# Optimization experiments

Measured on AMD Instinct MI355X. Metric: run time of the kernel, lower is better.

## Reference

```python
"""Two layers of a chunk-causal hybrid streaming encoder (parallel short-conv + multi-head latent attention mixers, Griffin-style gated merge, sandwich RMSNorm, SwiGLU FFN), run for two request groups with shared weights.

Inputs:
  x_prompt    (BATCH, SEQ, D_MODEL)          first SEQ frames of BATCH new streams (positions 0..SEQ-1)
  x_sample    (DEC_BATCH, DEC_SEQ, D_MODEL)  next DEC_SEQ frames of DEC_BATCH running streams (positions PAST_LEN..)
  state_conv  (DEPTH, DEC_BATCH, CONV_W-1, D_CONV)   last 2 rows of the gated conv input u = C * (W_in x)
  cache_ckv   (DEPTH, DEC_BATCH, PAST_LEN, KV_LORA)  normalised MLA compressed KV latent of the past frames
  cache_krope (DEPTH, DEC_BATCH, PAST_LEN, QK_ROPE)  decoupled rotary key (rotated) of the past frames
  weights stacked along a leading DEPTH axis.
Outputs (tuple):
  y_prompt           (BATCH, SEQ, D_MODEL)
  y_sample           (DEC_BATCH, DEC_SEQ, D_MODEL)
  new_conv_prompt    (DEPTH, BATCH, CONV_W-1, D_CONV)
  new_ckv_prompt     (DEPTH, BATCH, SEQ, KV_LORA)
  new_krope_prompt   (DEPTH, BATCH, SEQ, QK_ROPE)
  new_conv_sample    (DEPTH, DEC_BATCH, CONV_W-1, D_CONV)
  new_ckv_sample     (DEPTH, DEC_BATCH, DEC_SEQ, KV_LORA)
  new_krope_sample   (DEPTH, DEC_BATCH, DEC_SEQ, QK_ROPE)
"""
import jax, jax.numpy as jnp
from jax import lax

D_MODEL = 1024
BATCH = 16
SEQ = 2048
DEPTH = 2
DEC_BATCH = 8
DEC_SEQ = 32
PAST_LEN = 2048

CHUNK = 64
D_CONV = 1024
CONV_W = 3
N_HEADS = 16
QK_NOPE = 64
QK_ROPE = 32
V_HEAD = 64
Q_LORA = 384
KV_LORA = 256
D_FF = 2816
ROPE_THETA = 10000.0
EPS = 1e-6
Q_BLOCK = 128
ATTN_SCALE = (QK_NOPE + QK_ROPE) ** -0.5
NEG_INF = -1e30
D_IN = 3 * D_CONV + Q_LORA + KV_LORA + QK_ROPE + 2 * D_MODEL


def rmsnorm(x, g):
    xf = x.astype(jnp.float32)
    y = xf * lax.rsqrt(jnp.mean(xf * xf, axis=-1, keepdims=True) + EPS)
    return (y * g.astype(jnp.float32)).astype(x.dtype)


def apply_rope(x, pos):
    half = QK_ROPE // 2
    inv = ROPE_THETA ** (-jnp.arange(half, dtype=jnp.float32) / half)
    ang = pos.astype(jnp.float32)[:, None] * inv[None, :]
    cos = jnp.cos(ang)[None, :, None, :]
    sin = jnp.sin(ang)[None, :, None, :]
    xf = x.astype(jnp.float32)
    x1, x2 = xf[..., :half], xf[..., half:]
    return jnp.concatenate([x1 * cos - x2 * sin, x1 * sin + x2 * cos], axis=-1).astype(x.dtype)


def attend_block(q_nope, q_rope, q_pos, k_nope, k_rope, v, k_pos):
    s = (jnp.einsum('bqhn,bkhn->bhqk', q_nope, k_nope)
         + jnp.einsum('bqhr,bkr->bhqk', q_rope, k_rope))
    s = s.astype(jnp.float32) * ATTN_SCALE
    mask = (k_pos // CHUNK)[None, :] <= (q_pos // CHUNK)[:, None]
    s = jnp.where(mask[None, None], s, jnp.float32(NEG_INF))
    p = jax.nn.softmax(s, axis=-1).astype(v.dtype)
    return jnp.einsum('bhqk,bkhv->bqhv', p, v)


def mixer(h, pos, conv_hist, ckv_past, krope_past, k_pos, w_in, norm_q, norm_kv,
          w_uq, w_ukv, conv_w, w_conv_out, w_attn_out, w_merge):
    bsz, s_len, _ = h.shape
    proj = h @ w_in
    o1, o2, o3 = D_CONV, 2 * D_CONV, 3 * D_CONV
    o4 = o3 + Q_LORA
    o5 = o4 + KV_LORA
    o6 = o5 + QK_ROPE
    o7 = o6 + D_MODEL
    b_g, c_g, xin, q_lat, ckv, k_r, g_a, g_b = jnp.split(proj, [o1, o2, o3, o4, o5, o6, o7], axis=-1)

    u = c_g * xin
    u_ext = jnp.concatenate([conv_hist, u], axis=1)
    conv = (conv_w[0] * u_ext[:, 0:s_len] + conv_w[1] * u_ext[:, 1:s_len + 1]
            + conv_w[2] * u_ext[:, 2:s_len + 2])
    y_a = (b_g * conv) @ w_conv_out
    new_conv = u_ext[:, -(CONV_W - 1):]

    q = (rmsnorm(q_lat, norm_q) @ w_uq).reshape(bsz, s_len, N_HEADS, QK_NOPE + QK_ROPE)
    q_nope, q_rope = q[..., :QK_NOPE], apply_rope(q[..., QK_NOPE:], pos)
    c_new = rmsnorm(ckv, norm_kv)
    kr_new = apply_rope(k_r[:, :, None, :], pos)[:, :, 0]
    if ckv_past is None:
        c_all, kr_all = c_new, kr_new
    else:
        c_all = jnp.concatenate([ckv_past, c_new], axis=1)
        kr_all = jnp.concatenate([krope_past, kr_new], axis=1)
    n_keys = c_all.shape[1]
    kv = (c_all @ w_ukv).reshape(bsz, n_keys, N_HEADS, QK_NOPE + V_HEAD)
    k_nope, v = kv[..., :QK_NOPE], kv[..., QK_NOPE:]
    if ckv_past is None:
        n_blk = s_len // Q_BLOCK
        qn_b = jnp.moveaxis(q_nope.reshape(bsz, n_blk, Q_BLOCK, N_HEADS, QK_NOPE), 1, 0)
        qr_b = jnp.moveaxis(q_rope.reshape(bsz, n_blk, Q_BLOCK, N_HEADS, QK_ROPE), 1, 0)
        pos_b = pos.reshape(n_blk, Q_BLOCK)
        out = lax.map(lambda a: attend_block(a[0], a[1], a[2], k_nope, kr_all, v, k_pos),
                      (qn_b, qr_b, pos_b))
        attn = jnp.moveaxis(out, 0, 1).reshape(bsz, s_len, N_HEADS * V_HEAD)
    else:
        attn = attend_block(q_nope, q_rope, pos, k_nope, kr_all, v, k_pos).reshape(bsz, s_len, N_HEADS * V_HEAD)
    y_b = attn @ w_attn_out

    mixed = (jax.nn.sigmoid(g_a) * y_a + jax.nn.sigmoid(g_b) * y_b) @ w_merge
    return mixed, new_conv, c_new, kr_new


def layer(x, pos, k_pos, conv_hist, ckv_past, krope_past, w_in, norm_attn_pre, norm_attn_post,
          norm_q, norm_kv, w_uq, w_ukv, conv_w, w_conv_out, w_attn_out, w_merge,
          norm_ffn_pre, norm_ffn_post, w_gate_up, w_down):
    m, new_conv, c_new, kr_new = mixer(rmsnorm(x, norm_attn_pre), pos, conv_hist, ckv_past, krope_past,
                                       k_pos, w_in, norm_q, norm_kv, w_uq, w_ukv, conv_w,
                                       w_conv_out, w_attn_out, w_merge)
    x = x + rmsnorm(m, norm_attn_post)
    gu = rmsnorm(x, norm_ffn_pre) @ w_gate_up
    f = (jax.nn.silu(gu[..., :D_FF]) * gu[..., D_FF:]) @ w_down
    x = x + rmsnorm(f, norm_ffn_post)
    return x, new_conv, c_new, kr_new


def setup_inputs(seed: int = 0) -> dict:
    key = jax.random.key(seed)
    ks = jax.random.split(key, 24)
    f32 = jnp.float32

    def nrm(k, shape, scale):
        return jax.random.normal(k, shape, f32) * scale

    def gain(k, n):
        return 1.0 + 0.05 * jax.random.normal(k, (DEPTH, n), f32)

    return {
        "x_prompt": nrm(ks[0], (BATCH, SEQ, D_MODEL), 1.0),
        "x_sample": nrm(ks[1], (DEC_BATCH, DEC_SEQ, D_MODEL), 1.0),
        "state_conv": nrm(ks[2], (DEPTH, DEC_BATCH, CONV_W - 1, D_CONV), 1.0),
        "cache_ckv": nrm(ks[3], (DEPTH, DEC_BATCH, PAST_LEN, KV_LORA), 1.0),
        "cache_krope": nrm(ks[4], (DEPTH, DEC_BATCH, PAST_LEN, QK_ROPE), 1.0),
        "w_in": nrm(ks[5], (DEPTH, D_MODEL, D_IN), D_MODEL ** -0.5),
        "norm_attn_pre": gain(ks[6], D_MODEL),
        "norm_attn_post": gain(ks[7], D_MODEL),
        "norm_q": gain(ks[8], Q_LORA),
        "norm_kv": gain(ks[9], KV_LORA),
        "w_uq": nrm(ks[10], (DEPTH, Q_LORA, N_HEADS * (QK_NOPE + QK_ROPE)), Q_LORA ** -0.5),
        "w_ukv": nrm(ks[11], (DEPTH, KV_LORA, N_HEADS * (QK_NOPE + V_HEAD)), KV_LORA ** -0.5),
        "conv_w": nrm(ks[12], (DEPTH, CONV_W, D_CONV), CONV_W ** -0.5),
        "w_conv_out": nrm(ks[13], (DEPTH, D_CONV, D_MODEL), D_CONV ** -0.5),
        "w_attn_out": nrm(ks[14], (DEPTH, N_HEADS * V_HEAD, D_MODEL), (N_HEADS * V_HEAD) ** -0.5),
        "w_merge": nrm(ks[15], (DEPTH, D_MODEL, D_MODEL), D_MODEL ** -0.5),
        "norm_ffn_pre": gain(ks[16], D_MODEL),
        "norm_ffn_post": gain(ks[17], D_MODEL),
        "w_gate_up": nrm(ks[18], (DEPTH, D_MODEL, 2 * D_FF), D_MODEL ** -0.5),
        "w_down": nrm(ks[19], (DEPTH, D_FF, D_MODEL), D_FF ** -0.5),
    }


def reference(x_prompt, x_sample, state_conv, cache_ckv, cache_krope, w_in, norm_attn_pre,
              norm_attn_post, norm_q, norm_kv, w_uq, w_ukv, conv_w, w_conv_out, w_attn_out,
              w_merge, norm_ffn_pre, norm_ffn_post, w_gate_up, w_down):
    s_p = x_prompt.shape[1]
    s_s = x_sample.shape[1]
    past = cache_ckv.shape[2]
    pos_p = jnp.arange(s_p, dtype=jnp.int32)
    pos_s = past + jnp.arange(s_s, dtype=jnp.int32)
    kpos_s = jnp.arange(past + s_s, dtype=jnp.int32)
    hist_p = jnp.zeros((x_prompt.shape[0], CONV_W - 1, D_CONV), x_prompt.dtype)

    xp, xs = x_prompt, x_sample
    conv_p, ckv_p, kr_p, conv_s, ckv_s, kr_s = [], [], [], [], [], []
    for l in range(DEPTH):
        w = (w_in[l], norm_attn_pre[l], norm_attn_post[l], norm_q[l], norm_kv[l], w_uq[l], w_ukv[l],
             conv_w[l], w_conv_out[l], w_attn_out[l], w_merge[l], norm_ffn_pre[l], norm_ffn_post[l],
             w_gate_up[l], w_down[l])
        xp, nc, cn, kn = layer(xp, pos_p, pos_p, hist_p, None, None, *w)
        conv_p.append(nc); ckv_p.append(cn); kr_p.append(kn)
        xs, nc, cn, kn = layer(xs, pos_s, kpos_s, state_conv[l], cache_ckv[l], cache_krope[l], *w)
        conv_s.append(nc); ckv_s.append(cn); kr_s.append(kn)

    return (xp, xs, jnp.stack(conv_p), jnp.stack(ckv_p), jnp.stack(kr_p),
            jnp.stack(conv_s), jnp.stack(ckv_s), jnp.stack(kr_s))
```

## Files before the change

kernel.hip:

```cpp
#include <hip/hip_runtime.h>
#include <hip/hip_cooperative_groups.h>
#include <cstdio>
#include <cstdint>
namespace cg = cooperative_groups;
constexpr int NWAVES = 8;
constexpr int D = 1024, TP = 32768, TS = 256, T = TP + TS, SEQ = 2048, NB = 16, DB = 8, DSEQ = 32, PAST = 2048, SKEYS = PAST + DSEQ, KT = TP + DB * SKEYS;
constexpr int DIN = 5792, DINP = 5888, QL = 384, KVL = 256, RP = 32, DFF = 2816, NH = 16, LATP = 768;
constexpr int G0_ROWS = 16384, G1_ROWS = T - G0_ROWS, G1_KEYS = KT - G0_ROWS, VT_LD = 33024;
constexpr float EPS = 1e-6f;
constexpr float QSCALE = 0.10206207261596577f * 1.4426950408889634f;
static_assert(T % 256 == 0 && G1_ROWS % 256 == 0 && G1_KEYS % 256 == 0 && KT % 256 == 0 && G1_KEYS == VT_LD, "tiles");
constexpr size_t O_Y = 0, O_CONV_P = (size_t)T * D, O_CKV_P = O_CONV_P + 2 * NB * 2 * D, O_KR_P = O_CKV_P + (size_t)2 * TP * KVL, O_CONV_S = O_KR_P + (size_t)2 * TP * RP,
                 O_CKV_S = O_CONV_S + 2 * DB * 2 * D, O_KR_S = O_CKV_S + (size_t)2 * TS * KVL, O_END = O_KR_S + (size_t)2 * TS * RP;
static_assert(O_END == 52936704, "d_out size");
constexpr size_t MiB = 1u << 20, U1 = (size_t)T * D * 2;
constexpr size_t WS_RSA = 256 * 1024, WS_RSB = 512 * 1024;
constexpr size_t WS_ROPE = 1 * MiB, WS_W = 2 * MiB, WS_R0 = 40 * MiB, WS_R1 = WS_R0 + U1, WS_R2 = WS_R1 + U1, WS_R3 = WS_R2 + U1, WS_R6 = WS_R3 + 178 * MiB;
constexpr size_t WS_QLN = WS_R6, WS_CALL = WS_QLN + (size_t)T * QL * 2, WS_KR = WS_CALL + (size_t)KT * KVL * 2, WS_END = WS_KR + (size_t)KT * RP * 2;
constexpr size_t W_IN = 0, W_UQ = W_IN + (size_t)DINP * D, W_UK = W_UQ + (size_t)1536 * QL, W_UV = W_UK + (size_t)1024 * KVL, W_CONV = W_UV + (size_t)1024 * KVL,
                 W_ATTN = W_CONV + (size_t)D * D, W_MERGE = W_ATTN + (size_t)D * D, W_GU = W_MERGE + (size_t)D * D, W_DOWN = W_GU + (size_t)2 * DFF * D, W_END = W_DOWN + (size_t)D * DFF;
static_assert(WS_W + W_END * 2 <= WS_R0, "weights fit");
constexpr size_t WS_BG = WS_R3, WS_U = WS_R3 + U1, WS_LAT = WS_R3 + 2 * U1;
constexpr size_t WS_QN = WS_R3, WS_QR = WS_QN + (size_t)G1_ROWS * 1024 * 2, WS_KN = WS_QR + (size_t)G1_ROWS * 512 * 2, WS_VT = WS_KN + (size_t)G1_KEYS * 1024 * 2, WS_GEND = WS_VT + (size_t)1024 * VT_LD * 2;
static_assert(WS_GEND <= WS_R6 && WS_LAT + (size_t)T * LATP * 2 <= WS_R6 && WS_R3 + (size_t)T * DFF * 2 <= WS_R6, "R3 region");
// ... 96 lines not shown
                            v1[0] = bflo(y.z) + bflo(g.z) * v1[0]; v1[1] = bfhi(y.z) + bfhi(g.z) * v1[1]; v1[2] = bflo(y.w) + bflo(g.w) * v1[2]; v1[3] = bfhi(y.w) + bfhi(g.w) * v1[3];
                        }
                        u32x4e w; w.x = cvt_pk_bf16(v0[0], v0[1]); w.y = cvt_pk_bf16(v0[2], v0[3]); w.z = cvt_pk_bf16(v1[0], v1[1]); w.w = cvt_pk_bf16(v1[2], v1[3]);
                        *(u32x4e*)(base + off) = w;
                    }
                }
        }
    }
};
template <class Epi, class Sched, bool ALIGN_EPI = false, bool SP2 = false>
__device__ __forceinline__ void gemm_phase(PG8_LAS unsigned char* lds, const Gemm g, const Sched& S, const Epi& E) {
    int tid_ = threadIdx.x; asm volatile("" : "+v"(tid_));
    const int tid = tid_, wid = __builtin_amdgcn_readfirstlane(tid >> 6), lane = tid & 63, wr = wid >> 2, wc = wid & 3, fr = lane & 15, fq = lane >> 4;
    const int K = g.K, nt = K / BK;
    unsigned voffA[2], voffB[2];
#pragma unroll
    for (int i = 0; i < 2; ++i) { int R, C; stage_rc(tid * 16 + i * 8192, R, C); const int Rb = Epi::PERM ? ((R & ~31) + perm32(R & 31)) : R;
        voffA[i] = (unsigned)(R * K + C) * 2u; voffB[i] = (unsigned)(Rb * K + C) * 2u; }
    const size_t kstep = (size_t)(BK * 2);
    const size_t hstep = (size_t)HALF * K * 2;
    const size_t tstep = 2 * hstep;
    const unsigned ldsw = (unsigned)wid * 1024u;
    const int aoff = lds_byte(wr * 64 + fr, fq * 8), boff = lds_byte(wc * 32 + fr, fq * 8);
#define PG8_SA(b, h) (((b) * 2 + (h)) * HTB)
#define PG8_SB(b, h) ((4 + (b) * 2 + (h)) * HTB)
#define PG8_STAGE(bufoff, gbase, voff) do { _Pragma("unroll") for (int _i = 0; _i < 2; ++_i) \
        __builtin_amdgcn_global_load_lds((const unsigned*)((const char*)(gbase) + (voff)[_i]), (PG8_LAS unsigned*)(lds + (bufoff) + ldsw + _i * 8192), 16, 0, 0); } while (0)
#define PG8_LDA(dst, b, h) do { _Pragma("unroll") for (int m = 0; m < 4; ++m) _Pragma("unroll") for (int k = 0; k < 2; ++k) dst[m][k] = *(const PG8_LAS bf16x8*)(lds + PG8_SA(b, h) + aoff + m * 2048 + k * 1024); } while (0)
#define PG8_LDB(dst, b, h) do { _Pragma("unroll") for (int n = 0; n < 2; ++n) _Pragma("unroll") for (int k = 0; k < 2; ++k) dst[n][k] = *(const PG8_LAS bf16x8*)(lds + PG8_SB(b, h) + boff + n * 2048 + k * 1024); } while (0)
#define PG8_MMA(ai, bj, At, Bt) do { __builtin_amdgcn_s_setprio(1); _Pragma("unroll") for (int m = 0; m < 4; ++m) _Pragma("unroll") for (int n = 0; n < 2; ++n) _Pragma("unroll") for (int k = 0; k < 2; ++k) \
        acc[ai][bj][m][n] = __builtin_amdgcn_mfma_f32_16x16x32_bf16(Bt[n][k], At[m][k], acc[ai][bj][m][n], 0, 0, 0); __builtin_amdgcn_s_setprio(0); } while (0)
#define PG8_WAIT_V(n) asm volatile("s_waitcnt vmcnt(" #n ")" ::: "memory")
#define PG8_WAIT_L(n) asm volatile("s_waitcnt lgkmcnt(" #n ")" ::: "memory")
#define PG8_BAR __builtin_amdgcn_s_barrier()
#define PG8_SCHED __builtin_amdgcn_sched_barrier(0)
    Unit cur, nxt; int ui = 0;
    if (!S.next(0, cur)) return;
    f32x4 acc[2][2][4][2];
#pragma unroll
    for (int a = 0; a < 2; ++a)
#pragma unroll
        for (int b = 0; b < 2; ++b)
#pragma unroll
            for (int m = 0; m < 4; ++m)
#pragma unroll
                for (int n = 0; n < 2; ++n) acc[a][b][m][n] = (f32x4){0.f, 0.f, 0.f, 0.f};
    bf16x8 At[4][2], B0[2][2], B1[2][2];
    const char* cA = (const char*)g.A + (size_t)cur.pm * tstep; const char* cB = (const char*)g.Bt + (size_t)cur.pn * tstep;
    S.a_ready(cur);
    if constexpr (SP2) {
        PG8_STAGE(PG8_SB(0, 0), cB, voffB); PG8_STAGE(PG8_SB(0, 1), cB + hstep, voffB); PG8_STAGE(PG8_SA(0, 0), cA, voffA); PG8_STAGE(PG8_SA(0, 1), cA + hstep, voffA);
        if (wr == 1) PG8_BAR;
        PG8_WAIT_V(2); PG8_BAR;
        PG8_STAGE(PG8_SB(1, 0), cB + kstep, voffB); PG8_STAGE(PG8_SA(1, 0), cA + kstep, voffA); PG8_STAGE(PG8_SB(1, 1), cB + hstep + kstep, voffB);
        PG8_WAIT_V(6); PG8_BAR;
    } else {
        PG8_STAGE(PG8_SB(0, 0), cB, voffB); PG8_STAGE(PG8_SA(0, 0), cA, voffA); PG8_STAGE(PG8_SB(0, 1), cB + hstep, voffB); PG8_STAGE(PG8_SA(0, 1), cA + hstep, voffA);
        if (wr == 1) PG8_BAR;
        PG8_WAIT_V(4); PG8_BAR;
        PG8_STAGE(PG8_SB(1, 0), cB + kstep, voffB); PG8_STAGE(PG8_SA(1, 0), cA + kstep, voffA); PG8_STAGE(PG8_SB(1, 1), cB + hstep + kstep, voffB);
        PG8_WAIT_V(6); PG8_BAR;
    }
    for (;;) {
        const bool has_next = S.next(ui + 1, nxt);
        const char* nA = has_next ? (const char*)g.A + (size_t)nxt.pm * tstep : cA; const char* nB = has_next ? (const char*)g.Bt + (size_t)nxt.pn * tstep : cB;
        for (int t = 0; t < nt; t += 2) {
            const bool last = (t == nt - 2);
            const char* a1 = cA + (size_t)(t + 1) * kstep;
            const char* a2 = last ? nA : cA + (size_t)(t + 2) * kstep; const char* b2 = last ? nB : cB + (size_t)(t + 2) * kstep;
            const char* a3 = a2 + kstep; const char* b3 = b2 + kstep;
            if (last && has_next) S.a_ready(nxt);
            if constexpr (SP2) {
            PG8_LDB(B0, 0, 0); PG8_LDB(B1, 0, 1); PG8_SCHED; PG8_LDA(At, 0, 0); PG8_STAGE(PG8_SA(1, 1), a1 + hstep, voffA);
            PG8_WAIT_V(8); PG8_WAIT_L(0); PG8_BAR; PG8_MMA(0, 0, At, B0); PG8_MMA(0, 1, At, B1); PG8_BAR; PG8_SCHED;
            PG8_LDA(At, 0, 1); PG8_STAGE(PG8_SB(0, 0), b2, voffB); PG8_STAGE(PG8_SB(0, 1), b2 + hstep, voffB); PG8_STAGE(PG8_SA(0, 0), a2, voffA);
            PG8_WAIT_V(8); PG8_WAIT_L(0); PG8_BAR; PG8_MMA(1, 0, At, B0); PG8_MMA(1, 1, At, B1); PG8_BAR; PG8_SCHED;
            PG8_LDB(B0, 1, 0); PG8_LDB(B1, 1, 1); PG8_SCHED; PG8_LDA(At, 1, 0); PG8_STAGE(PG8_SA(0, 1), a2 + hstep, voffA);
            PG8_WAIT_V(8); PG8_WAIT_L(0); PG8_BAR; PG8_MMA(0, 0, At, B0); PG8_MMA(0, 1, At, B1); PG8_BAR; PG8_SCHED;
            PG8_LDA(At, 1, 1); PG8_STAGE(PG8_SB(1, 0), b3, voffB); PG8_STAGE(PG8_SB(1, 1), b3 + hstep, voffB); PG8_STAGE(PG8_SA(1, 0), a3, voffA);
            PG8_WAIT_V(8); PG8_WAIT_L(0); PG8_BAR; PG8_MMA(1, 0, At, B0); PG8_MMA(1, 1, At, B1); PG8_BAR; PG8_SCHED;
            } else {
            PG8_LDB(B0, 0, 0); PG8_SCHED; PG8_LDA(At, 0, 0); PG8_STAGE(PG8_SA(1, 1), a1 + hstep, voffA);
            PG8_WAIT_L(8); PG8_BAR; PG8_WAIT_L(0); PG8_MMA(0, 0, At, B0); PG8_BAR; PG8_SCHED;
            PG8_LDB(B1, 0, 1); PG8_STAGE(PG8_SB(0, 0), b2, voffB);
            PG8_BAR; PG8_WAIT_L(0); PG8_MMA(0, 1, At, B1); PG8_BAR;
            PG8_LDA(At, 0, 1); PG8_STAGE(PG8_SA(0, 0), a2, voffA);
            PG8_BAR; PG8_WAIT_L(0); PG8_MMA(1, 0, At, B0); PG8_BAR; PG8_SCHED;
            PG8_STAGE(PG8_SB(0, 1), b2 + hstep, voffB);
            PG8_WAIT_V(6); PG8_BAR; PG8_MMA(1, 1, At, B1); PG8_BAR;
            PG8_LDB(B0, 1, 0); PG8_SCHED; PG8_LDA(At, 1, 0); PG8_STAGE(PG8_SA(0, 1), a2 + hstep, voffA);
            PG8_WAIT_L(8); PG8_BAR; PG8_WAIT_L(0); PG8_MMA(0, 0, At, B0); PG8_BAR; PG8_SCHED;
            PG8_LDB(B1, 1, 1); PG8_STAGE(PG8_SB(1, 0), b3, voffB);
            PG8_BAR; PG8_WAIT_L(0); PG8_MMA(0, 1, At, B1); PG8_BAR;
            PG8_LDA(At, 1, 1); PG8_STAGE(PG8_SA(1, 0), a3, voffA);
            PG8_BAR; PG8_WAIT_L(0); PG8_MMA(1, 0, At, B0); PG8_BAR; PG8_SCHED;
            PG8_STAGE(PG8_SB(1, 1), b3 + hstep, voffB);
            PG8_WAIT_V(6); PG8_BAR; PG8_MMA(1, 1, At, B1); PG8_BAR;
            }
        }
        if constexpr (ALIGN_EPI) { if (wr == 0) PG8_BAR; }
        if constexpr (!Epi::AFTER_DRAIN) { E(acc, cur, wr, wc, fr, fq); S.done(cur); }
        if (!has_next) break;
#pragma unroll
        for (int a = 0; a < 2; ++a)
#pragma unroll
            for (int b = 0; b < 2; ++b)
#pragma unroll
                for (int m = 0; m < 4; ++m)
#pragma unroll
                    for (int n = 0; n < 2; ++n) acc[a][b][m][n] = (f32x4){0.f, 0.f, 0.f, 0.f};
        cur = nxt; cA = nA; cB = nB; ++ui;
        if constexpr (ALIGN_EPI) { if (wr == 1) PG8_BAR; }
    }
    PG8_WAIT_V(0);
    if constexpr (!ALIGN_EPI) { if (wr == 0) PG8_BAR; }
    PG8_BAR;
    if constexpr (Epi::AFTER_DRAIN) { E.fused(acc, cur, wr, wc, fr, fq, lds, wid, lane); S.done(cur); }
#undef PG8_SA
#undef PG8_SB
#undef PG8_STAGE
#undef PG8_LDA
#undef PG8_LDB
#undef PG8_MMA
#undef PG8_WAIT_V
#undef PG8_WAIT_L
#undef PG8_BAR
#undef PG8_SCHED
}
}

#define LAS __attribute__((address_space(3)))
typedef unsigned short bf16_t;
typedef short bf16x8 __attribute__((ext_vector_type(8)));
typedef float f32x4 __attribute__((ext_vector_type(4)));
typedef float f32x16 __attribute__((ext_vector_type(16)));
typedef unsigned u32x4 __attribute__((ext_vector_type(4)));
typedef unsigned u32x2 __attribute__((ext_vector_type(2)));
struct Args { const float* in[20]; float* out; unsigned char* ws; int st_lo, st_hi; };

struct Frame {
    LAS unsigned char* lds; int tid, lane, wave, G;
    const float* const* in; float* out; unsigned char* ws;
};
__device__ __forceinline__ float wave_sum(float v) {
#pragma unroll
    for (int o = 1; o < 64; o <<= 1) v += __shfl_xor(v, o);
    return v;
}
__device__ __forceinline__ unsigned pk2(float lo, float hi) { return pg8::cvt_pk_bf16(lo, hi); }
__device__ __forceinline__ float bflo(unsigned w) { return __uint_as_float(w << 16); }
__device__ __forceinline__ float bfhi(unsigned w) { return __uint_as_float(w & 0xffff0000u); }
__device__ __forceinline__ float bf2f(bf16_t b) { return __uint_as_float(((unsigned)b) << 16); }

__device__ __forceinline__ void transpose_item(const float* W, int K, int N, bf16_t* dst_row0  , int k0, int n0, LAS float* scr, int lane, const float* gain) {
#pragma unroll 8
    for (int i = 0; i < 32; ++i) { const int kk = 2 * i + (lane >> 5); scr[kk * 33 + (lane & 31)] = W[(size_t)(k0 + kk) * N + n0 + (lane & 31)] * (gain ? gain[k0 + kk] : 1.f); }
    asm volatile("s_waitcnt lgkmcnt(0)" ::: "memory");
    const int c = lane & 7;
#pragma unroll
    for (int j = 0; j < 4; ++j) { const int n = (lane >> 3) + 8 * j; const LAS float* s = scr + (8 * c) * 33 + n;
        u32x4 o; o.x = pk2(s[0 * 33], s[1 * 33]); o.y = pk2(s[2 * 33], s[3 * 33]); o.z = pk2(s[4 * 33], s[5 * 33]); o.w = pk2(s[6 * 33], s[7 * 33]);
        *(u32x4*)(dst_row0 + (size_t)n * K + k0 + 8 * c) = o; }
    asm volatile("s_waitcnt lgkmcnt(0)" ::: "memory");
}
__device__ __forceinline__ size_t wdst(int mat, int n0) {
    switch (mat) {
    case 0: {
        int r;
        if (n0 < 1024) r = n0;
        else if (n0 < 2048) { const int j = n0 - 1024; r = 1024 + (j >> 7) * 256 + (j & 127); }
        else if (n0 < 3072) { const int j = n0 - 2048; r = 1024 + (j >> 7) * 256 + 128 + (j & 127); }
        else if (n0 < 3744) r = 5120 + (n0 - 3072);
        else r = 3072 + (n0 - 3744);
        return W_IN + (size_t)r * D; }
    case 1: { const int g = n0 >> 5, h = g / 3, part = g % 3; const int r = part < 2 ? h * 64 + part * 32 : 1024 + h * 32; return W_UQ + (size_t)r * QL; }
    case 2: { const int h = n0 >> 7, e = n0 & 127; return e < 64 ? W_UK + (size_t)(h * 64 + e) * KVL : W_UV + (size_t)(h * 64 + e - 64) * KVL; }
    case 3: return W_CONV + (size_t)n0 * D;
    case 4: return W_ATTN + (size_t)n0 * D;
    case 5: return W_MERGE + (size_t)n0 * D;
    case 6: { int r; if (n0 < DFF) r = (n0 >> 7) * 256 + (n0 & 127); else { const int j = n0 - DFF; r = (j >> 7) * 256 + 128 + (j & 127); } return W_GU + (size_t)r * D; }
    default: return W_DOWN + (size_t)n0 * DFF;
    }
}
__device__ __forceinline__ void convert_weights(Frame& F, int l) {
    LAS float* scr = (LAS float*)(F.lds + F.wave * 16384);
    bf16_t* Wb = (bf16_t*)(F.ws + WS_W);
    const int gw = blockIdx.x * NWAVES + F.wave, NGW = F.G * NWAVES;
    constexpr int I0 = 16 * (DIN / 32), I1 = 6 * 48, I2 = 4 * 64, I3 = 16 * 32, I6 = 16 * (2 * DFF / 32), I7 = 44 * 32;
    constexpr int NIT = I0 + I1 + I2 + 3 * I3 + I6 + I7;
    for (int it = gw; it < NIT; it += NGW) {
        int r = it, mat, K, N; const float* src; const float* gain = nullptr;
        if (r < I0) { mat = 0; K = D; N = DIN; src = F.in[5] + (size_t)l * D * DIN; gain = F.in[6] + l * D; }
        else if ((r -= I0) < I1) { mat = 1; K = QL; N = 1536; src = F.in[10] + (size_t)l * QL * 1536; }
        else if ((r -= I1) < I2) { mat = 2; K = KVL; N = 2048; src = F.in[11] + (size_t)l * KVL * 2048; }
        else if ((r -= I2) < I3) { mat = 3; K = D; N = D; src = F.in[13] + (size_t)l * D * D; }
        else if ((r -= I3) < I3) { mat = 4; K = D; N = D; src = F.in[14] + (size_t)l * D * D; }
        else if ((r -= I3) < I3) { mat = 5; K = D; N = D; src = F.in[15] + (size_t)l * D * D; }
        else if ((r -= I3) < I6) { mat = 6; K = D; N = 2 * DFF; src = F.in[18] + (size_t)l * D * 2 * DFF; gain = F.in[16] + l * D; }
        else { r -= I6; mat = 7; K = DFF; N = D; src = F.in[19] + (size_t)l * DFF * D; }
        const int nblk = N / 32, kb = r / nblk, nb = r % nblk;
        transpose_item(src, K, N, Wb + wdst(mat, nb * 32), kb * 64, nb * 32, scr, F.lane, gain);
    }
    for (int i = (blockIdx.x * 512 + F.tid); i < (DINP - DIN) * D / 8; i += F.G * 512) *(u32x4*)(Wb + W_IN + (size_t)DIN * D + (size_t)i * 8) = (u32x4){0u, 0u, 0u, 0u};
}
__device__ __forceinline__ void build_rope(Frame& F) {
    float* rope = (float*)(F.ws + WS_ROPE);
    for (int i = blockIdx.x * 512 + F.tid; i < SKEYS * 16; i += F.G * 512) {
        const int pos = i >> 4, f = i & 15;
        const int a = f & 3; const double q = a == 0 ? 1.0 : (a == 1 ? 0.5623413251903491 : (a == 2 ? 0.31622776601683794 : 0.1778279410038923));
        const int bq = f >> 2; const double p10 = bq == 0 ? 1.0 : (bq == 1 ? 0.1 : (bq == 2 ? 0.01 : 0.001));
        const double rev = (double)pos * (q * p10) * 0.15915494309189535;
        const float fr = (float)(rev - __builtin_rint(rev));
        rope[pos * 32 + f] = __builtin_amdgcn_cosf(fr); rope[pos * 32 + 16 + f] = __builtin_amdgcn_sinf(fr);
    }
}
__device__ __forceinline__ const float* xrow_in(Frame& F, int m) { return m < TP ? F.in[0] + (size_t)m * D : F.in[1] + (size_t)(m - TP) * D; }
__device__ __forceinline__ void store_norm_bf16(bf16_t* orow, const f32x4 (&v)[4], float rstd, const float* g, int lane) {
#pragma unroll
    for (int j = 0; j < 4; ++j) { const f32x4 gg = *(const f32x4*)(g + 4 * lane + 256 * j);
        u32x2 w; w.x = pk2(v[j][0] * rstd * gg[0], v[j][1] * rstd * gg[1]); w.y = pk2(v[j][2] * rstd * gg[2], v[j][3] * rstd * gg[3]);
        *(u32x2*)(orow + 4 * lane + 256 * j) = w; }
}
__device__ __forceinline__ float sumsq16(const f32x4 (&v)[4]) { float s = 0.f;
#pragma unroll
    for (int j = 0; j < 4; ++j) s += (v[j][0] * v[j][0] + v[j][1] * v[j][1]) + (v[j][2] * v[j][2] + v[j][3] * v[j][3]);
    return wave_sum(s); }
__device__ __forceinline__ void store_bf16_row(bf16_t* orow, const f32x4 (&v)[4], int lane) {
#pragma unroll
    for (int j = 0; j < 2; ++j) { u32x4 w; w.x = pk2(v[2 * j][0], v[2 * j][1]); w.y = pk2(v[2 * j][2], v[2 * j][3]); w.z = pk2(v[2 * j + 1][0], v[2 * j + 1][1]); w.w = pk2(v[2 * j + 1][2], v[2 * j + 1][3]); *(u32x4*)(orow + 8 * lane + 512 * j) = w; }
}
__device__ __forceinline__ void load_bf16_row(f32x4 (&v)[4], const bf16_t* irow, int lane) {
#pragma unroll
    for (int j = 0; j < 2; ++j) { const u32x4 w = *(const u32x4*)(irow + 8 * lane + 512 * j); v[2 * j] = (f32x4){bflo(w.x), bfhi(w.x), bflo(w.y), bfhi(w.y)}; v[2 * j + 1] = (f32x4){bflo(w.z), bfhi(w.z), bflo(w.w), bfhi(w.w)}; }
}
constexpr int RB = 4;
__device__ __forceinline__ void phase_norm_in(Frame& F) {
    bf16_t* XA = (bf16_t*)(F.out + O_Y); float* RSA = (float*)(F.ws + WS_RSA);
    const int gw = blockIdx.x * NWAVES + F.wave, NGW = F.G * NWAVES;
    for (int m0 = gw; m0 < T; m0 += RB * NGW) { f32x4 v[RB][4];
#pragma unroll
        for (int q = 0; q < RB; ++q) { const int m = m0 + q * NGW; if (m < T) { const float* xr = xrow_in(F, m);
#pragma unroll
            for (int j = 0; j < 4; ++j) v[q][j] = *(const f32x4*)(xr + 8 * F.lane + 512 * (j >> 1) + 4 * (j & 1)); } }
#pragma unroll
        for (int q = 0; q < RB; ++q) { const int m = m0 + q * NGW; if (m < T) {
            const float rstd = rsqrtf(sumsq16(v[q]) * (1.f / D) + EPS);
            store_bf16_row(XA + (size_t)m * D, v[q], F.lane); if (F.lane == 0) RSA[m] = rstd; } } }
}
__device__ __forceinline__ void phase_h(Frame& F, int l) {
    const bf16_t* XA = (const bf16_t*)(F.out + O_Y); bf16_t* XB = (bf16_t*)(F.ws + WS_R2); float* RSB = (float*)(F.ws + WS_RSB);
    const bf16_t* Mo = (const bf16_t*)(F.ws + WS_R3 + U1);
    const float* gp = F.in[7] + l * D;
    f32x4 gg[4];
#pragma unroll
    for (int j = 0; j < 4; ++j) gg[j] = *(const f32x4*)(gp + 8 * F.lane + 512 * (j >> 1) + 4 * (j & 1));
    const int gw = blockIdx.x * NWAVES + F.wave, NGW = F.G * NWAVES;
    for (int m0 = gw; m0 < T; m0 += RB * NGW) { f32x4 x[RB][4], mm[RB][4];
#pragma unroll
        for (int q = 0; q < RB; ++q) { const int m = m0 + q * NGW; if (m < T) { load_bf16_row(x[q], XA + (size_t)m * D, F.lane); load_bf16_row(mm[q], Mo + (size_t)m * D, F.lane); } }
#pragma unroll
        for (int q = 0; q < RB; ++q) { const int m = m0 + q * NGW; if (m < T) {
            const float rm = rsqrtf(sumsq16(mm[q]) * (1.f / D) + EPS);
#pragma unroll
            for (int j = 0; j < 4; ++j) x[q][j] = x[q][j] + mm[q][j] * rm * gg[j];
            const float rstd = rsqrtf(sumsq16(x[q]) * (1.f / D) + EPS);
            store_bf16_row(XB + (size_t)m * D, x[q], F.lane); if (F.lane == 0) RSB[m] = rstd; } } }
}
__device__ __forceinline__ void phase_k(Frame& F, int l) {
    bf16_t* XA = (bf16_t*)(F.out + O_Y); const bf16_t* XB = (const bf16_t*)(F.ws + WS_R2); float* RSA = (float*)(F.ws + WS_RSA);
    const bf16_t* Fo = (const bf16_t*)(F.ws + WS_R1); float* Y = F.out + O_Y;
    const float* gp = F.in[17] + l * D;
    f32x4 gg[4];
#pragma unroll
    for (int j = 0; j < 4; ++j) gg[j] = *(const f32x4*)(gp + 8 * F.lane + 512 * (j >> 1) + 4 * (j & 1));
    const int gw = blockIdx.x * NWAVES + F.wave, NGW = F.G * NWAVES;
    for (int m0 = gw; m0 < T; m0 += RB * NGW) { f32x4 x[RB][4], mm[RB][4];
#pragma unroll
        for (int q = 0; q < RB; ++q) { const int m = m0 + q * NGW; if (m < T) { load_bf16_row(x[q], XB + (size_t)m * D, F.lane); load_bf16_row(mm[q], Fo + (size_t)m * D, F.lane); } }
#pragma unroll
        for (int q = 0; q < RB; ++q) { const int m = m0 + q * NGW; if (m < T) {
            const float rm = rsqrtf(sumsq16(mm[q]) * (1.f / D) + EPS);
#pragma unroll
            for (int j = 0; j < 4; ++j) x[q][j] = x[q][j] + mm[q][j] * rm * gg[j];
            if (l == 0) { const float rstd = rsqrtf(sumsq16(x[q]) * (1.f / D) + EPS); store_bf16_row(XA + (size_t)m * D, x[q], F.lane); if (F.lane == 0) RSA[m] = rstd; }
            else {
#pragma unroll
                for (int j = 0; j < 4; ++j) *(f32x4*)(Y + (size_t)m * D + 8 * F.lane + 512 * (j >> 1) + 4 * (j & 1)) = x[q][j]; } } } }
}
__device__ __forceinline__ void ld16bf(float (&d)[16], const bf16_t* p) {
    const u32x4 a = *(const u32x4*)p, b = *(const u32x4*)(p + 8);
    d[0] = bflo(a.x); d[1] = bfhi(a.x); d[2] = bflo(a.y); d[3] = bfhi(a.y); d[4] = bflo(a.z); d[5] = bfhi(a.z); d[6] = bflo(a.w); d[7] = bfhi(a.w);
    d[8] = bflo(b.x); d[9] = bfhi(b.x); d[10] = bflo(b.y); d[11] = bfhi(b.y); d[12] = bflo(b.z); d[13] = bfhi(b.z); d[14] = bflo(b.w); d[15] = bfhi(b.w);
}
__device__ __forceinline__ void cvt16(float (&d)[16], const u32x4 a, const u32x4 b) {
    d[0] = bflo(a.x); d[1] = bfhi(a.x); d[2] = bflo(a.y); d[3] = bfhi(a.y); d[4] = bflo(a.z); d[5] = bfhi(a.z); d[6] = bflo(a.w); d[7] = bfhi(a.w);
    d[8] = bflo(b.x); d[9] = bfhi(b.x); d[10] = bflo(b.y); d[11] = bfhi(b.y); d[12] = bflo(b.z); d[13] = bfhi(b.z); d[14] = bflo(b.w); d[15] = bfhi(b.w);
}
__device__ __forceinline__ void ld16f(float (&d)[16], const float* p) {
#pragma unroll
    for (int j = 0; j < 4; ++j) { const f32x4 a = *(const f32x4*)(p + 4 * j); d[4 * j] = a[0]; d[4 * j + 1] = a[1]; d[4 * j + 2] = a[2]; d[4 * j + 3] = a[3]; }
}
__device__ __forceinline__ void phase_c(Frame& F, int l) {
    const bf16_t* Bg = (const bf16_t*)(F.ws + WS_BG); const bf16_t* U = (const bf16_t*)(F.ws + WS_U); const bf16_t* LAT = (const bf16_t*)(F.ws + WS_LAT);
    bf16_t* YAin = (bf16_t*)(F.ws + WS_R0); bf16_t* QLn = (bf16_t*)(F.ws + WS_QLN); bf16_t* Call = (bf16_t*)(F.ws + WS_CALL); bf16_t* KR = (bf16_t*)(F.ws + WS_KR);
    const float* rope = (const float*)(F.ws + WS_ROPE);
    const int lane = F.lane;
    { const float* cc = F.in[3] + (size_t)l * DB * PAST * KVL; const float* ck = F.in[4] + (size_t)l * DB * PAST * RP;
      for (int i = blockIdx.x * 512 + F.tid; i < DB * PAST * KVL / 8; i += F.G * 512) { const int e = i * 8, b = e / (PAST * KVL), r = e % (PAST * KVL);
          const f32x4 a = *(const f32x4*)(cc + e), c = *(const f32x4*)(cc + e + 4);
          *(u32x4*)(Call + (size_t)(TP + b * SKEYS) * KVL + r) = (u32x4){pk2(a[0], a[1]), pk2(a[2], a[3]), pk2(c[0], c[1]), pk2(c[2], c[3])}; }
      for (int i = blockIdx.x * 512 + F.tid; i < DB * PAST * RP / 8; i += F.G * 512) { const int e = i * 8, b = e / (PAST * RP), r = e % (PAST * RP);
          const f32x4 a = *(const f32x4*)(ck + e), c = *(const f32x4*)(ck + e + 4);
          *(u32x4*)(KR + (size_t)(TP + b * SKEYS) * RP + r) = (u32x4){pk2(a[0], a[1]), pk2(a[2], a[3]), pk2(c[0], c[1]), pk2(c[2], c[3])}; } }
    float cw0[16], cw1[16], cw2[16];
    ld16f(cw0, F.in[12] + (size_t)l * 3 * D + 16 * lane); ld16f(cw1, F.in[12] + (size_t)l * 3 * D + D + 16 * lane); ld16f(cw2, F.in[12] + (size_t)l * 3 * D + 2 * D + 16 * lane);
    float gq[8], gk[8];
#pragma unroll
    for (int i = 0; i < 8; ++i) { gq[i] = lane < 48 ? F.in[8][l * QL + 8 * lane + i] : 0.f; gk[i] = lane < 32 ? F.in[9][l * KVL + 8 * lane + i] : 0.f; }
    const int gw = blockIdx.x * NWAVES + F.wave, NGW = F.G * NWAVES;
    for (int run = gw; run < T / 8; run += NGW) {
        const int t0 = run * 8; const bool smp = t0 >= TP;
        const int b = smp ? (t0 - TP) / DSEQ : t0 / SEQ, s0 = smp ? (t0 - TP) % DSEQ : t0 % SEQ, slen = smp ? DSEQ : SEQ;
        float up1[16], up2[16];
        if (s0 == 0) {
            if (smp) { const float* hs = F.in[2] + ((size_t)(l * DB + b) * 2) * D + 16 * lane; ld16f(up2, hs); ld16f(up1, hs + D); }
            else {
#pragma unroll
                for (int i = 0; i < 16; ++i) { up1[i] = 0.f; up2[i] = 0.f; } }
        } else { ld16bf(up1, U + (size_t)(t0 - 1) * D + 16 * lane); ld16bf(up2, U + (size_t)(t0 - 2) * D + 16 * lane); }
#pragma unroll 1
        for (int i4 = 0; i4 < 8; i4 += 2) {
            u32x4 rU[2][2], rB[2][2], rQ[2], rC[2]; unsigned rR1[2], rR2[2];
#pragma unroll
            for (int q = 0; q < 2; ++q) { const int t = t0 + i4 + q; const bf16_t* lat = LAT + (size_t)t * LATP;
                rU[q][0] = *(const u32x4*)(U + (size_t)t * D + 16 * lane); rU[q][1] = *(const u32x4*)(U + (size_t)t * D + 16 * lane + 8);
                rB[q][0] = *(const u32x4*)(Bg + (size_t)t * D + 16 * lane); rB[q][1] = *(const u32x4*)(Bg + (size_t)t * D + 16 * lane + 8);
                rQ[q] = (u32x4){0u, 0u, 0u, 0u}; rC[q] = rQ[q]; rR1[q] = 0u; rR2[q] = 0u;
                if (lane < 48) rQ[q] = *(const u32x4*)(lat + 8 * lane);
                if (lane < 32) rC[q] = *(const u32x4*)(lat + QL + 8 * lane);
                if (lane < 16) { rR1[q] = lat[QL + KVL + lane]; rR2[q] = lat[QL + KVL + 16 + lane]; } }
#pragma unroll
            for (int q = 0; q < 2; ++q) {
            const int t = t0 + i4 + q, s = s0 + i4 + q;
            float uc[16], bg[16], y[16];
            cvt16(uc, rU[q][0], rU[q][1]); cvt16(bg, rB[q][0], rB[q][1]);
#pragma unroll
            for (int i = 0; i < 16; ++i) y[i] = bg[i] * (cw0[i] * up2[i] + cw1[i] * up1[i] + cw2[i] * uc[i]);
            *(u32x4*)(YAin + (size_t)t * D + 16 * lane) = (u32x4){pk2(y[0], y[1]), pk2(y[2], y[3]), pk2(y[4], y[5]), pk2(y[6], y[7])};
            *(u32x4*)(YAin + (size_t)t * D + 16 * lane + 8) = (u32x4){pk2(y[8], y[9]), pk2(y[10], y[11]), pk2(y[12], y[13]), pk2(y[14], y[15])};
            if (s >= slen - 2) {
                float* oc = smp ? F.out + O_CONV_S + ((size_t)(l * DB + b) * 2 + (s - (slen - 2))) * D : F.out + O_CONV_P + ((size_t)(l * NB + b) * 2 + (s - (slen - 2))) * D;
#pragma unroll
                for (int j = 0; j < 4; ++j) *(f32x4*)(oc + 16 * lane + 4 * j) = (f32x4){uc[4 * j], uc[4 * j + 1], uc[4 * j + 2], uc[4 * j + 3]};
            }
#pragma unroll
            for (int i = 0; i < 16; ++i) { up2[i] = up1[i]; up1[i] = uc[i]; }
            const size_t krow = smp ? (size_t)(TP + b * SKEYS + PAST + s) : (size_t)t;
            const int pos = smp ? PAST + s : s;
            { float v[8]; const u32x4 w = rQ[q];
              v[0] = bflo(w.x); v[1] = bfhi(w.x); v[2] = bflo(w.y); v[3] = bfhi(w.y); v[4] = bflo(w.z); v[5] = bfhi(w.z); v[6] = bflo(w.w); v[7] = bfhi(w.w);
              float ss = 0.f;
#pragma unroll
              for (int i = 0; i < 8; ++i) ss += v[i] * v[i];
              const float r = rsqrtf(wave_sum(ss) * (1.f / QL) + EPS);
              if (lane < 48) *(u32x4*)(QLn + (size_t)t * QL + 8 * lane) = (u32x4){pk2(v[0] * r * gq[0], v[1] * r * gq[1]), pk2(v[2] * r * gq[2], v[3] * r * gq[3]), pk2(v[4] * r * gq[4], v[5] * r * gq[5]), pk2(v[6] * r * gq[6], v[7] * r * gq[7])}; }
            { float v[8]; const u32x4 w = rC[q];
              v[0] = bflo(w.x); v[1] = bfhi(w.x); v[2] = bflo(w.y); v[3] = bfhi(w.y); v[4] = bflo(w.z); v[5] = bfhi(w.z); v[6] = bflo(w.w); v[7] = bfhi(w.w);
              float ss = 0.f;
#pragma unroll
              for (int i = 0; i < 8; ++i) ss += v[i] * v[i];
              const float r = rsqrtf(wave_sum(ss) * (1.f / KVL) + EPS);
              if (lane < 32) {
#pragma unroll
                  for (int i = 0; i < 8; ++i) v[i] = v[i] * r * gk[i];
                  float* oc = smp ? F.out + O_CKV_S + ((size_t)l * TS + (t - TP)) * KVL : F.out + O_CKV_P + ((size_t)l * TP + t) * KVL;
                  *(f32x4*)(oc + 8 * lane) = (f32x4){v[0], v[1], v[2], v[3]}; *(f32x4*)(oc + 8 * lane + 4) = (f32x4){v[4], v[5], v[6], v[7]};
                  *(u32x4*)(Call + krow * KVL + 8 * lane) = (u32x4){pk2(v[0], v[1]), pk2(v[2], v[3]), pk2(v[4], v[5]), pk2(v[6], v[7])}; } }
            if (lane < 16) { const float x1 = __uint_as_float(rR1[q] << 16), x2 = __uint_as_float(rR2[q] << 16); const float c = rope[pos * 32 + lane], sn = rope[pos * 32 + 16 + lane];
                const float o1 = x1 * c - x2 * sn, o2 = x1 * sn + x2 * c;
                float* ok = smp ? F.out + O_KR_S + ((size_t)l * TS + (t - TP)) * RP : F.out + O_KR_P + ((size_t)l * TP + t) * RP;
                ok[lane] = o1; ok[16 + lane] = o2;
                KR[krow * RP + lane] = (bf16_t)(pk2(o1, o1) & 0xffffu); KR[krow * RP + 16 + lane] = (bf16_t)(pk2(o2, o2) & 0xffffu); }
            }
        }
    }
}
namespace att {
constexpr int KP = 208, VP = 144, KB = 64 * KP, VB = 64 * VP, BUFB = KB + VB;
struct Ptrs { const bf16_t *Qn, *Qr, *Kn, *Vt, *KR; bf16_t* ATT; const float* rope; };
__device__ __forceinline__ float fmax3(float a, float b, float c) { return fmaxf(fmaxf(a, b), c); }
__device__ __forceinline__ void tile_core(const bf16x8 (&kf)[2][6], const bf16x8 (&vf)[2][4], const bf16x8 (&qf)[6], float& m, float& l, f32x16 (&o)[2], int nvalid, int hi) {
    f32x16 p0, p1;
#pragma unroll
    for (int r = 0; r < 16; ++r) { p0[r] = 0.f; p1[r] = 0.f; }
#pragma unroll
    for (int d0 = 0; d0 < 6; ++d0) { p0 = __builtin_amdgcn_mfma_f32_32x32x16_bf16(kf[0][d0], qf[d0], p0, 0, 0, 0); p1 = __builtin_amdgcn_mfma_f32_32x32x16_bf16(kf[1][d0], qf[d0], p1, 0, 0, 0); }
    if (nvalid < 64) {
#pragma unroll
        for (int r = 0; r < 16; ++r) { const int kv = (r & 3) + 8 * (r >> 2) + 4 * hi; if (kv >= nvalid) p0[r] = -1e30f; if (kv + 32 >= nvalid) p1[r] = -1e30f; }
    }
    float rm = fmax3(p0[0], p0[1], p1[0]);
#pragma unroll
    for (int r = 1; r < 16; ++r) rm = fmax3(rm, p0[r], p1[r]);
    rm = fmaxf(rm, __shfl_xor(rm, 32));
    if (__any(rm > m)) { const float mn = fmaxf(m, rm), f = __builtin_amdgcn_exp2f(m - mn); l *= f; m = mn;
#pragma unroll
        for (int r = 0; r < 16; ++r) { o[0][r] *= f; o[1][r] *= f; } }
    float s = 0.f;
#pragma unroll
    for (int r = 0; r < 16; ++r) { p0[r] = __builtin_amdgcn_exp2f(p0[r] - m); p1[r] = __builtin_amdgcn_exp2f(p1[r] - m); s += p0[r] + p1[r]; }
    l += s;
    bf16x8 pa[4];
    { u32x4 w;
      w = (u32x4){pk2(p0[0], p0[1]), pk2(p0[2], p0[3]), pk2(p0[4], p0[5]), pk2(p0[6], p0[7])}; pa[0] = __builtin_bit_cast(bf16x8, w);
      w = (u32x4){pk2(p0[8], p0[9]), pk2(p0[10], p0[11]), pk2(p0[12], p0[13]), pk2(p0[14], p0[15])}; pa[1] = __builtin_bit_cast(bf16x8, w);
      w = (u32x4){pk2(p1[0], p1[1]), pk2(p1[2], p1[3]), pk2(p1[4], p1[5]), pk2(p1[6], p1[7])}; pa[2] = __builtin_bit_cast(bf16x8, w);
      w = (u32x4){pk2(p1[8], p1[9]), pk2(p1[10], p1[11]), pk2(p1[12], p1[13]), pk2(p1[14], p1[15])}; pa[3] = __builtin_bit_cast(bf16x8, w); }
#pragma unroll
    for (int db = 0; db < 2; ++db)
#pragma unroll
        for (int s4 = 0; s4 < 4; ++s4) o[db] = __builtin_amdgcn_mfma_f32_32x32x16_bf16(vf[db][s4], pa[s4], o[db], 0, 0, 0);
}
__device__ __forceinline__ void load_q(bf16x8 (&qf)[6], const bf16_t* qn, const bf16_t* qr, const float* rp, int hi) {
#pragma unroll
    for (int d0 = 0; d0 < 4; ++d0) qf[d0] = *(const bf16x8*)(qn + d0 * 16 + hi * 8);
    const u32x4 a = *(const u32x4*)(qr + hi * 8), b = *(const u32x4*)(qr + 16 + hi * 8);
    const f32x4 c0 = *(const f32x4*)(rp + hi * 8), c1 = *(const f32x4*)(rp + hi * 8 + 4), s0 = *(const f32x4*)(rp + 16 + hi * 8), s1 = *(const f32x4*)(rp + 16 + hi * 8 + 4);
    const float x1[8] = {bflo(a.x), bfhi(a.x), bflo(a.y), bfhi(a.y), bflo(a.z), bfhi(a.z), bflo(a.w), bfhi(a.w)};
    const float x2[8] = {bflo(b.x), bfhi(b.x), bflo(b.y), bfhi(b.y), bflo(b.z), bfhi(b.z), bflo(b.w), bfhi(b.w)};
    const float cs[8] = {c0[0], c0[1], c0[2], c0[3], c1[0], c1[1], c1[2], c1[3]}, sn[8] = {s0[0], s0[1], s0[2], s0[3], s1[0], s1[1], s1[2], s1[3]};
    float o1[8], o2[8];
#pragma unroll
    for (int j = 0; j < 8; ++j) { o1[j] = x1[j] * cs[j] - x2[j] * sn[j]; o2[j] = x1[j] * sn[j] + x2[j] * cs[j]; }
    u32x4 w1 = (u32x4){pk2(o1[0], o1[1]), pk2(o1[2], o1[3]), pk2(o1[4], o1[5]), pk2(o1[6], o1[7])}, w2 = (u32x4){pk2(o2[0], o2[1]), pk2(o2[2], o2[3]), pk2(o2[4], o2[5]), pk2(o2[6], o2[7])};
    qf[4] = __builtin_bit_cast(bf16x8, w1); qf[5] = __builtin_bit_cast(bf16x8, w2);
}
__device__ __forceinline__ void prompt_unit(LAS unsigned char* lds, const Ptrs& P, int qloc0, int qglob0, int kloc0, int kglob0, int h, int qb) {
    int tid_ = threadIdx.x; asm volatile("" : "+v"(tid_));
    const int tid = tid_, lane = tid & 63, r32 = lane & 31, hi = lane >> 5; const int wid = __builtin_amdgcn_readfirstlane(tid >> 6);
    const int NTL = 4 * qb + 4, cq = 4 * qb + (wid >> 1);
// ... 327 lines not shown
```

Before: 3.831 ms.

## Software-pipeline weight transpose loads and use contiguous per-lane row layout in norms

The weight conversion loop is split into a load stage held in registers and a finish stage that writes through LDS. Two items are kept in flight so the global loads for the next tile overlap the LDS transpose and store of the current one. Separately, the row load and store helpers for the RMSNorm phases now give each lane four contiguous elements per 256-element stride instead of 8-element chunks 512 apart, so fp32 accesses are fully coalesced. This costs 64 extra registers per lane in the conversion phase and uses narrower 8-byte bf16 accesses.

```diff
diff --git a/kernel.hip b/kernel.hip
--- a/kernel.hip
+++ b/kernel.hip
@@ -272,9 +272,13 @@
 __device__ __forceinline__ float bfhi(unsigned w) { return __uint_as_float(w & 0xffff0000u); }
 __device__ __forceinline__ float bf2f(bf16_t b) { return __uint_as_float(((unsigned)b) << 16); }
 
-__device__ __forceinline__ void transpose_item(const float* W, int K, int N, bf16_t* dst_row0  , int k0, int n0, LAS float* scr, int lane, const float* gain) {
-#pragma unroll 8
-    for (int i = 0; i < 32; ++i) { const int kk = 2 * i + (lane >> 5); scr[kk * 33 + (lane & 31)] = W[(size_t)(k0 + kk) * N + n0 + (lane & 31)] * (gain ? gain[k0 + kk] : 1.f); }
+__device__ __forceinline__ void tr_load(float (&v)[32], const float* W, int N, int k0, int n0, int lane, const float* gain) {
+#pragma unroll
+    for (int i = 0; i < 32; ++i) { const int kk = 2 * i + (lane >> 5); v[i] = W[(size_t)(k0 + kk) * N + n0 + (lane & 31)] * (gain ? gain[k0 + kk] : 1.f); }
+}
+__device__ __forceinline__ void tr_finish(const float (&v)[32], int K, bf16_t* dst_row0  , int k0, LAS float* scr, int lane) {
+#pragma unroll
+    for (int i = 0; i < 32; ++i) { const int kk = 2 * i + (lane >> 5); scr[kk * 33 + (lane & 31)] = v[i]; }
     asm volatile("s_waitcnt lgkmcnt(0)" ::: "memory");
     const int c = lane & 7;
 #pragma unroll
@@ -308,19 +312,32 @@
     const int gw = blockIdx.x * NWAVES + F.wave, NGW = F.G * NWAVES;
     constexpr int I0 = 16 * (DIN / 32), I1 = 6 * 48, I2 = 4 * 64, I3 = 16 * 32, I6 = 16 * (2 * DFF / 32), I7 = 44 * 32;
     constexpr int NIT = I0 + I1 + I2 + 3 * I3 + I6 + I7;
-    for (int it = gw; it < NIT; it += NGW) {
-        int r = it, mat, K, N; const float* src; const float* gain = nullptr;
-        if (r < I0) { mat = 0; K = D; N = DIN; src = F.in[5] + (size_t)l * D * DIN; gain = F.in[6] + l * D; }
-        else if ((r -= I0) < I1) { mat = 1; K = QL; N = 1536; src = F.in[10] + (size_t)l * QL * 1536; }
-        else if ((r -= I1) < I2) { mat = 2; K = KVL; N = 2048; src = F.in[11] + (size_t)l * KVL * 2048; }
-        else if ((r -= I2) < I3) { mat = 3; K = D; N = D; src = F.in[13] + (size_t)l * D * D; }
-        else if ((r -= I3) < I3) { mat = 4; K = D; N = D; src = F.in[14] + (size_t)l * D * D; }
-        else if ((r -= I3) < I3) { mat = 5; K = D; N = D; src = F.in[15] + (size_t)l * D * D; }
-        else if ((r -= I3) < I6) { mat = 6; K = D; N = 2 * DFF; src = F.in[18] + (size_t)l * D * 2 * DFF; gain = F.in[16] + l * D; }
-        else { r -= I6; mat = 7; K = DFF; N = D; src = F.in[19] + (size_t)l * DFF * D; }
-        const int nblk = N / 32, kb = r / nblk, nb = r % nblk;
-        transpose_item(src, K, N, Wb + wdst(mat, nb * 32), kb * 64, nb * 32, scr, F.lane, gain);
-    }
+#define CW_DECODE(it_, K_, N_, src_, gain_, dst_, k0_, n0_) do { int r = (it_), mat; gain_ = nullptr; \
+        if (r < I0) { mat = 0; K_ = D; N_ = DIN; src_ = F.in[5] + (size_t)l * D * DIN; gain_ = F.in[6] + l * D; } \
+        else if ((r -= I0) < I1) { mat = 1; K_ = QL; N_ = 1536; src_ = F.in[10] + (size_t)l * QL * 1536; } \
+        else if ((r -= I1) < I2) { mat = 2; K_ = KVL; N_ = 2048; src_ = F.in[11] + (size_t)l * KVL * 2048; } \
+        else if ((r -= I2) < I3) { mat = 3; K_ = D; N_ = D; src_ = F.in[13] + (size_t)l * D * D; } \
+        else if ((r -= I3) < I3) { mat = 4; K_ = D; N_ = D; src_ = F.in[14] + (size_t)l * D * D; } \
+        else if ((r -= I3) < I3) { mat = 5; K_ = D; N_ = D; src_ = F.in[15] + (size_t)l * D * D; } \
+        else if ((r -= I3) < I6) { mat = 6; K_ = D; N_ = 2 * DFF; src_ = F.in[18] + (size_t)l * D * 2 * DFF; gain_ = F.in[16] + l * D; } \
+        else { r -= I6; mat = 7; K_ = DFF; N_ = D; src_ = F.in[19] + (size_t)l * DFF * D; } \
+        const int nblk = N_ / 32, kb = r / nblk, nb = r % nblk; k0_ = kb * 64; n0_ = nb * 32; dst_ = Wb + wdst(mat, nb * 32); } while (0)
+    {
+        float va[32], vb[32];
+        int it = gw, Ka = 0, Na = 0, k0a = 0, n0a = 0, Kb = 0, Nb = 0, k0b = 0, n0b = 0; const float* sa = nullptr; const float* ga = nullptr; bf16_t* da = nullptr; const float* sb = nullptr; const float* gb = nullptr; bf16_t* db = nullptr;
+        if (it < NIT) { CW_DECODE(it, Ka, Na, sa, ga, da, k0a, n0a); tr_load(va, sa, Na, k0a, n0a, F.lane, ga); }
+        while (it < NIT) {
+            const int itb = it + NGW;
+            if (itb < NIT) { CW_DECODE(itb, Kb, Nb, sb, gb, db, k0b, n0b); tr_load(vb, sb, Nb, k0b, n0b, F.lane, gb); }
+            tr_finish(va, Ka, da, k0a, scr, F.lane);
+            if (itb >= NIT) break;
+            const int itc = itb + NGW;
+            if (itc < NIT) { CW_DECODE(itc, Ka, Na, sa, ga, da, k0a, n0a); tr_load(va, sa, Na, k0a, n0a, F.lane, ga); }
+            tr_finish(vb, Kb, db, k0b, scr, F.lane);
+            it = itc;
+        }
+    }
+#undef CW_DECODE
     for (int i = (blockIdx.x * 512 + F.tid); i < (DINP - DIN) * D / 8; i += F.G * 512) *(u32x4*)(Wb + W_IN + (size_t)DIN * D + (size_t)i * 8) = (u32x4){0u, 0u, 0u, 0u};
 }
 __device__ __forceinline__ void build_rope(Frame& F) {
@@ -347,11 +364,11 @@
     return wave_sum(s); }
 __device__ __forceinline__ void store_bf16_row(bf16_t* orow, const f32x4 (&v)[4], int lane) {
 #pragma unroll
-    for (int j = 0; j < 2; ++j) { u32x4 w; w.x = pk2(v[2 * j][0], v[2 * j][1]); w.y = pk2(v[2 * j][2], v[2 * j][3]); w.z = pk2(v[2 * j + 1][0], v[2 * j + 1][1]); w.w = pk2(v[2 * j + 1][2], v[2 * j + 1][3]); *(u32x4*)(orow + 8 * lane + 512 * j) = w; }
+    for (int j = 0; j < 4; ++j) { u32x2 w; w.x = pk2(v[j][0], v[j][1]); w.y = pk2(v[j][2], v[j][3]); *(u32x2*)(orow + 4 * lane + 256 * j) = w; }
 }
 __device__ __forceinline__ void load_bf16_row(f32x4 (&v)[4], const bf16_t* irow, int lane) {
 #pragma unroll
-    for (int j = 0; j < 2; ++j) { const u32x4 w = *(const u32x4*)(irow + 8 * lane + 512 * j); v[2 * j] = (f32x4){bflo(w.x), bfhi(w.x), bflo(w.y), bfhi(w.y)}; v[2 * j + 1] = (f32x4){bflo(w.z), bfhi(w.z), bflo(w.w), bfhi(w.w)}; }
+    for (int j = 0; j < 4; ++j) { const u32x2 w = *(const u32x2*)(irow + 4 * lane + 256 * j); v[j] = (f32x4){bflo(w.x), bfhi(w.x), bflo(w.y), bfhi(w.y)}; }
 }
 constexpr int RB = 4;
 __device__ __forceinline__ void phase_norm_in(Frame& F) {
@@ -361,7 +378,7 @@
 #pragma unroll
         for (int q = 0; q < RB; ++q) { const int m = m0 + q * NGW; if (m < T) { const float* xr = xrow_in(F, m);
 #pragma unroll
-            for (int j = 0; j < 4; ++j) v[q][j] = *(const f32x4*)(xr + 8 * F.lane + 512 * (j >> 1) + 4 * (j & 1)); } }
+            for (int j = 0; j < 4; ++j) v[q][j] = *(const f32x4*)(xr + 4 * F.lane + 256 * j); } }
 #pragma unroll
         for (int q = 0; q < RB; ++q) { const int m = m0 + q * NGW; if (m < T) {
             const float rstd = rsqrtf(sumsq16(v[q]) * (1.f / D) + EPS);
@@ -373,7 +390,7 @@
     const float* gp = F.in[7] + l * D;
     f32x4 gg[4];
 #pragma unroll
-    for (int j = 0; j < 4; ++j) gg[j] = *(const f32x4*)(gp + 8 * F.lane + 512 * (j >> 1) + 4 * (j & 1));
+    for (int j = 0; j < 4; ++j) gg[j] = *(const f32x4*)(gp + 4 * F.lane + 256 * j);
     const int gw = blockIdx.x * NWAVES + F.wave, NGW = F.G * NWAVES;
     for (int m0 = gw; m0 < T; m0 += RB * NGW) { f32x4 x[RB][4], mm[RB][4];
 #pragma unroll
@@ -392,7 +409,7 @@
     const float* gp = F.in[17] + l * D;
     f32x4 gg[4];
 #pragma unroll
-    for (int j = 0; j < 4; ++j) gg[j] = *(const f32x4*)(gp + 8 * F.lane + 512 * (j >> 1) + 4 * (j & 1));
+    for (int j = 0; j < 4; ++j) gg[j] = *(const f32x4*)(gp + 4 * F.lane + 256 * j);
     const int gw = blockIdx.x * NWAVES + F.wave, NGW = F.G * NWAVES;
     for (int m0 = gw; m0 < T; m0 += RB * NGW) { f32x4 x[RB][4], mm[RB][4];
 #pragma unroll
@@ -405,7 +422,7 @@
             if (l == 0) { const float rstd = rsqrtf(sumsq16(x[q]) * (1.f / D) + EPS); store_bf16_row(XA + (size_t)m * D, x[q], F.lane); if (F.lane == 0) RSA[m] = rstd; }
             else {
 #pragma unroll
-                for (int j = 0; j < 4; ++j) *(f32x4*)(Y + (size_t)m * D + 8 * F.lane + 512 * (j >> 1) + 4 * (j & 1)) = x[q][j]; } } } }
+                for (int j = 0; j < 4; ++j) *(f32x4*)(Y + (size_t)m * D + 4 * F.lane + 256 * j) = x[q][j]; } } } }
 }
 __device__ __forceinline__ void ld16bf(float (&d)[16], const bf16_t* p) {
     const u32x4 a = *(const u32x4*)p, b = *(const u32x4*)(p + 8);
```

Measured after the change: 3.742 ms. 2.3% less time.
